# Optimization experiments

Measured on AMD Instinct MI355X. Metric: run time of the kernel, lower is better.

## Reference

```python
"""One inference step of a 2-layer interleaved hybrid decoder (GLA / gated short-conv), post-LN DeepNorm.

Layer i uses mixer (i mod 2): layer 0 = gated linear attention (GLA, chunked, per-token causal),
layer 1 = gated short convolution (y = W_out(B * conv3(C * h))). Each layer is followed by a dense
squared-ReLU MLP. Every sub-layer is merged as x <- LayerNorm(ALPHA * x + f(x)).

Inputs:
  x_prompt  (BATCH, SEQ, D_MODEL)          new sequences, positions 0..SEQ-1
  x_sample  (DEC_BATCH, DEC_SEQ, D_MODEL)  new tokens at positions PAST_LEN..PAST_LEN+DEC_SEQ-1
  state_gla (N_GLA, DEC_BATCH, GLA_HEADS, GLA_DK_HEAD, GLA_DV_HEAD)  GLA recurrent matrix state
  state_conv (N_CONV, DEC_BATCH, CONV_WIDTH-1, D_MODEL)             last 2 conv input rows
  weights (see setup_inputs)
Returns the tuple:
  y_prompt             (BATCH, SEQ, D_MODEL)
  y_sample             (DEC_BATCH, DEC_SEQ, D_MODEL)
  new_state_gla_prompt (N_GLA, BATCH, GLA_HEADS, GLA_DK_HEAD, GLA_DV_HEAD)
  new_state_gla_sample (N_GLA, DEC_BATCH, GLA_HEADS, GLA_DK_HEAD, GLA_DV_HEAD)
  new_state_conv_prompt (N_CONV, BATCH, CONV_WIDTH-1, D_MODEL)
  new_state_conv_sample (N_CONV, DEC_BATCH, CONV_WIDTH-1, D_MODEL)
"""
import jax, jax.numpy as jnp
from jax import lax

D_MODEL = 1024
BATCH = 8
SEQ = 2048
DEPTH = 2
DEC_BATCH = 128
DEC_SEQ = 4

N_MIXERS = 2
GLA_HEADS = 4
GLA_DK = D_MODEL // 2
GLA_DV = D_MODEL
GLA_DK_HEAD = GLA_DK // GLA_HEADS
GLA_DV_HEAD = GLA_DV // GLA_HEADS
GLA_GATE_RANK = 16
GLA_TAU = 16.0
GLA_CHUNK = 64
GLA_IN = 2 * GLA_DK + 2 * GLA_DV + GLA_GATE_RANK
CONV_WIDTH = 3
D_FF = 4 * D_MODEL
N_GLA = (DEPTH + 1) // 2
N_CONV = DEPTH // 2
ALPHA = (2 * DEPTH) ** 0.25
BETA = (8 * DEPTH) ** -0.25
LN_EPS = 1e-5
RMS_EPS = 1e-6


def layer_norm(x, g, b):
    xf = x.astype(jnp.float32)
    mu = jnp.mean(xf, axis=-1, keepdims=True)
    var = jnp.mean(jnp.square(xf - mu), axis=-1, keepdims=True)
    return ((xf - mu) * lax.rsqrt(var + LN_EPS) * g.astype(jnp.float32) + b.astype(jnp.float32)).astype(x.dtype)


def gla_core(q, k, v, g, s0):
    """q,k,g: (B,T,H,dk) f32 (g = log forget gate); v: (B,T,H,dv) f32; s0: (B,H,dk,dv) f32.
    S_t = diag(exp(g_t)) S_{t-1} + k_t^T v_t ;  o_t = q_t S_t  (chunks only block the exact recurrence)."""
    bsz, t, nh, dk = q.shape
    dv = v.shape[-1]
    c = GLA_CHUNK if t % GLA_CHUNK == 0 else t
    n = t // c

    def blk(a):
        return a.reshape(bsz, n, c, nh, a.shape[-1]).transpose(0, 3, 1, 2, 4)

    q, k, v, g = blk(q), blk(k), blk(v), blk(g)
    b = jnp.cumsum(g, axis=3)
    b_last = b[..., -1:, :]
    q_dec = q * jnp.exp(b)
    k_dec = k * jnp.exp(-b)
    causal = jnp.tril(jnp.ones((c, c), dtype=bool))
    scores = jnp.where(causal, jnp.einsum('bhnid,bhnjd->bhnij', q_dec, k_dec), 0.0)
    o_intra = jnp.einsum('bhnij,bhnjv->bhniv', scores, v)
    kv = jnp.einsum('bhncd,bhncv->nbhdv', k * jnp.exp(b_last - b), v)
    decay = jnp.exp(b_last[..., 0, :]).transpose(2, 0, 1, 3)

    def step(s, inp):
        dec, kv_n = inp
        return dec[..., None] * s + kv_n, s

    s_final, s_prev = lax.scan(step, s0, (decay, kv))
    o_inter = jnp.einsum('bhncd,nbhdv->bhncv', q_dec, s_prev)
    o = (o_intra + o_inter).transpose(0, 2, 3, 1, 4).reshape(bsz, t, nh, dv)
    return o, s_final


def gla_mixer(x, s0, w_in, w_gate_up, b_gate, norm_g, w_o):
    bsz, t, _ = x.shape
    proj = x @ w_in
    q, k, v, r, gl = jnp.split(proj, [GLA_DK, 2 * GLA_DK, 2 * GLA_DK + GLA_DV, 2 * GLA_DK + 2 * GLA_DV], axis=-1)
    log_a = jax.nn.log_sigmoid((gl @ w_gate_up + b_gate).astype(jnp.float32)) / GLA_TAU
    q = q.astype(jnp.float32).reshape(bsz, t, GLA_HEADS, GLA_DK_HEAD) * (GLA_DK_HEAD ** -0.5)
    k = k.astype(jnp.float32).reshape(bsz, t, GLA_HEADS, GLA_DK_HEAD)
    v = v.astype(jnp.float32).reshape(bsz, t, GLA_HEADS, GLA_DV_HEAD)
    g = log_a.reshape(bsz, t, GLA_HEADS, GLA_DK_HEAD)
    o, s = gla_core(q, k, v, g, s0.astype(jnp.float32))
    o = o * lax.rsqrt(jnp.mean(jnp.square(o), axis=-1, keepdims=True) + RMS_EPS) * norm_g.astype(jnp.float32)
    o = o.reshape(bsz, t, GLA_DV).astype(x.dtype) * jax.nn.silu(r)
    return o @ w_o, s.astype(s0.dtype)


def conv_mixer(x, buf, w_in, w_conv, w_out):
    t = x.shape[1]
    bg, cg, h = jnp.split(x @ w_in, 3, axis=-1)
    u = cg * h
    full = jnp.concatenate([buf.astype(u.dtype), u], axis=1)
    conv = full[:, 0:t, :] * w_conv[0]
    for i in range(1, CONV_WIDTH):
        conv = conv + full[:, i:i + t, :] * w_conv[i]
    return (bg * conv) @ w_out, full[:, -(CONV_WIDTH - 1):, :].astype(buf.dtype)


def mlp(x, w_up, w_down):
    return jnp.square(jax.nn.relu(x @ w_up)) @ w_down


def trunk(x, gla_states, conv_bufs, gla_w_in, gla_w_gate_up, gla_b_gate, gla_norm_g, gla_w_o,
          conv_w_in, conv_w_conv, conv_w_out, mlp_w_up, mlp_w_down, ln1_g, ln1_b, ln2_g, ln2_b):
    new_gla, new_conv = [], []
    for i in range(DEPTH):
        j = i // N_MIXERS
        if i % N_MIXERS == 0:
            h, s = gla_mixer(x, gla_states[j], gla_w_in[j], gla_w_gate_up[j], gla_b_gate[j], gla_norm_g[j], gla_w_o[j])
            new_gla.append(s)
        else:
            h, s = conv_mixer(x, conv_bufs[j], conv_w_in[j], conv_w_conv[j], conv_w_out[j])
            new_conv.append(s)
        x = layer_norm(ALPHA * x + h, ln1_g[i], ln1_b[i])
        x = layer_norm(ALPHA * x + mlp(x, mlp_w_up[i], mlp_w_down[i]), ln2_g[i], ln2_b[i])
    return x, jnp.stack(new_gla), jnp.stack(new_conv)


def setup_inputs(seed: int = 0) -> dict:
    key = jax.random.key(seed)
    ks = jax.random.split(key, 20)
    nrm = jax.random.normal
    f32 = jnp.float32
    return {
        "x_prompt": nrm(ks[0], (BATCH, SEQ, D_MODEL), f32),
        "x_sample": nrm(ks[1], (DEC_BATCH, DEC_SEQ, D_MODEL), f32),
        "state_gla": 0.5 * nrm(ks[2], (N_GLA, DEC_BATCH, GLA_HEADS, GLA_DK_HEAD, GLA_DV_HEAD), f32),
        "state_conv": nrm(ks[3], (N_CONV, DEC_BATCH, CONV_WIDTH - 1, D_MODEL), f32),
        "gla_w_in": nrm(ks[4], (N_GLA, D_MODEL, GLA_IN), f32) * D_MODEL ** -0.5,
        "gla_w_gate_up": nrm(ks[5], (N_GLA, GLA_GATE_RANK, GLA_DK), f32) * GLA_GATE_RANK ** -0.5,
        "gla_b_gate": 0.1 * nrm(ks[6], (N_GLA, GLA_DK), f32),
        "gla_norm_g": 1.0 + 0.01 * nrm(ks[7], (N_GLA, GLA_HEADS, GLA_DV_HEAD), f32),
        "gla_w_o": nrm(ks[8], (N_GLA, GLA_DV, D_MODEL), f32) * (GLA_DV ** -0.5 * BETA),
        "conv_w_in": nrm(ks[9], (N_CONV, D_MODEL, 3 * D_MODEL), f32) * D_MODEL ** -0.5,
        "conv_w_conv": nrm(ks[10], (N_CONV, CONV_WIDTH, D_MODEL), f32) * CONV_WIDTH ** -0.5,
        "conv_w_out": nrm(ks[11], (N_CONV, D_MODEL, D_MODEL), f32) * (D_MODEL ** -0.5 * BETA),
        "mlp_w_up": nrm(ks[12], (DEPTH, D_MODEL, D_FF), f32) * D_MODEL ** -0.5,
        "mlp_w_down": nrm(ks[13], (DEPTH, D_FF, D_MODEL), f32) * (D_FF ** -0.5 * BETA),
        "ln1_g": 1.0 + 0.01 * nrm(ks[14], (DEPTH, D_MODEL), f32),
        "ln1_b": 0.01 * nrm(ks[15], (DEPTH, D_MODEL), f32),
        "ln2_g": 1.0 + 0.01 * nrm(ks[16], (DEPTH, D_MODEL), f32),
        "ln2_b": 0.01 * nrm(ks[17], (DEPTH, D_MODEL), f32),
    }


def reference(x_prompt, x_sample, state_gla, state_conv, gla_w_in, gla_w_gate_up, gla_b_gate, gla_norm_g,
              gla_w_o, conv_w_in, conv_w_conv, conv_w_out, mlp_w_up, mlp_w_down, ln1_g, ln1_b, ln2_g, ln2_b):
    weights = (gla_w_in, gla_w_gate_up, gla_b_gate, gla_norm_g, gla_w_o, conv_w_in, conv_w_conv, conv_w_out,
               mlp_w_up, mlp_w_down, ln1_g, ln1_b, ln2_g, ln2_b)
    gla0 = jnp.zeros((N_GLA, BATCH, GLA_HEADS, GLA_DK_HEAD, GLA_DV_HEAD), state_gla.dtype)
    conv0 = jnp.zeros((N_CONV, BATCH, CONV_WIDTH - 1, D_MODEL), state_conv.dtype)
    y_prompt, gla_p, conv_p = trunk(x_prompt, gla0, conv0, *weights)
    y_sample, gla_s, conv_s = trunk(x_sample, state_gla, state_conv, *weights)
    return (y_prompt, y_sample, gla_p, gla_s, conv_p, conv_s)
```

## Files before the change

### kernel.hip

```cpp
#include <hip/hip_runtime.h>
#include <hip/hip_cooperative_groups.h>
#include <cstdio>
#include <cstdint>
namespace cg = cooperative_groups;
namespace pg8 {
#define PG8_LAS __attribute__((address_space(3)))
typedef unsigned short bf16_t;
typedef short bf16x8 __attribute__((ext_vector_type(8)));
typedef float f32x4 __attribute__((ext_vector_type(4)));
typedef unsigned u32x4 __attribute__((ext_vector_type(4)));
constexpr int BM = 256, BK = 64, HALF = 128, HTB = HALF * BK * 2  , STAGE_BYTES = 8 * HTB, NXCD = 8, WGM = 8;

__host__ __device__ __forceinline__ int lds_byte(int r, int c) { const int st = (r >> 4) * 2 + (c >> 5), rr = r & 15, cc = c & 31, ob = rr * 64 + cc * 2; return st * 1024 + (ob ^ (((ob >> 9) & 1) << 5)); }
__host__ __device__ __forceinline__ void stage_rc(int b, int& R, int& C) { const int st = b / 1024, sb = b % 1024, swz = sb ^ (((sb >> 9) & 1) << 5); R = (st >> 1) * 16 + swz / 64; C = (st & 1) * 32 + (swz % 64) / 2; }
__host__ __device__ __forceinline__ int perm32(int rho) { const int n = rho >> 4, i = rho & 15; return 8 * (i >> 2) + 4 * n + (i & 3); }

struct Unit { int pm, pn; };
struct Gemm { const bf16_t* A; const bf16_t* Bt; int M, N, K; };

struct StaticOrder {
    int nM, nN, nwg, G, c;
    __host__ __device__ void init(int M, int N, int G_, int c_) { nM = M / BM; nN = N / BM; nwg = nM * nN; G = G_; c = c_; }
    __host__ __device__ bool next(int i, Unit& u) const {
        const long L = (long)i * G + c; if (L >= nwg) return false;
// ... 197 lines not shown
#undef PG8_SB
#undef PG8_STAGE
#undef PG8_LDA
#undef PG8_LDB
#undef PG8_MMA
#undef PG8_WAIT_V
#undef PG8_WAIT_L
#undef PG8_BAR
#undef PG8_SCHED
}
}
#define LAS __attribute__((address_space(3)))
typedef unsigned short bf16;
typedef float f32x4 __attribute__((ext_vector_type(4)));
typedef short bf16x8 __attribute__((ext_vector_type(8)));
typedef unsigned v4u __attribute__((ext_vector_type(4)));
typedef unsigned v2u __attribute__((ext_vector_type(2)));

constexpr int NWAVES = 8, NT = NWAVES * 64;
constexpr int D = 1024, NP = 16384, NS = 512, M = NP + NS, FF = 4096, SEQ = 2048;
constexpr int GIN = 3088;
constexpr float ALPHA = 1.4142135623730951f, LN_EPS = 1e-5f, RMS_EPS = 1e-6f;
constexpr int LDS_BYTES = 147456, MISC_OFF = 131072 + 8192;
constexpr size_t O_Y = 0, O_GLAP = 17301504, O_GLAS = 18350080, O_CONVP = 35127296, O_CONVS = 35143680;
constexpr size_t MiB = 1u << 20;
constexpr size_t WS_WGIN = 1 * MiB, WS_WCIN = 7 * MiB, WS_WO = 13 * MiB, WS_WOUT = 15 * MiB, WS_WUP0 = 17 * MiB, WS_WUP1 = 25 * MiB, WS_WDN0 = 33 * MiB, WS_WDN1 = 41 * MiB;
constexpr size_t WS_R0 = 49 * MiB;
constexpr size_t WS_R1 = 82 * MiB;
constexpr size_t WS_QD = 115 * MiB, WS_KD = WS_QD + (size_t)M * 512 * 2, WS_KS = WS_KD + (size_t)M * 512 * 2, WS_V = WS_KS + (size_t)M * 512 * 2, WS_RS = WS_V + (size_t)M * 1024 * 2;
constexpr size_t WS_H = 115 * MiB;
static_assert(WS_RS + (size_t)M * 1024 * 2 <= 256 * MiB && WS_H + (size_t)M * FF * 2 <= 256 * MiB, "ws map");

__device__ __forceinline__ float bf2f(unsigned h) { return __uint_as_float(h << 16); }
__device__ __forceinline__ unsigned f2bf(float f) { unsigned u = __builtin_bit_cast(unsigned, f); return (u + 0x7fffu + ((u >> 16) & 1u)) >> 16; }
__device__ __forceinline__ unsigned pk2(float lo, float hi) { return f2bf(lo) | (f2bf(hi) << 16); }
__device__ __forceinline__ float wave_sum(float v) {
#pragma unroll
    for (int o = 1; o < 64; o <<= 1) v += __shfl_xor(v, o);
    return v;
}
#define LDS_WAIT() asm volatile("s_waitcnt lgkmcnt(0)" ::: "memory")

__device__ __forceinline__ void transpose_item(const float* W, int K, int N, int ld, bf16* WT, LAS float* scr, int item, int lane) {
    const int nblk = N / 32, kb = item / nblk, nb = item % nblk, k0 = 64 * kb, n0 = 32 * nb;
#pragma unroll 8
    for (int i = 0; i < 32; ++i) { const int kk = 2 * i + (lane >> 5); scr[kk * 33 + (lane & 31)] = W[(size_t)(k0 + kk) * ld + n0 + (lane & 31)]; }
    LDS_WAIT(); asm volatile("" ::: "memory");
    const int c = lane & 7;
#pragma unroll
    for (int j = 0; j < 4; ++j) { const int n = (lane >> 3) + 8 * j; const LAS float* s = scr + (8 * c) * 33 + n;
        v4u o; o.x = pk2(s[0 * 33], s[1 * 33]); o.y = pk2(s[2 * 33], s[3 * 33]); o.z = pk2(s[4 * 33], s[5 * 33]); o.w = pk2(s[6 * 33], s[7 * 33]);
        *(v4u*)(WT + (size_t)(n0 + n) * K + k0 + 8 * c) = o; }
    LDS_WAIT(); asm volatile("" ::: "memory");
}

template <bool OUT_F32>
__device__ __forceinline__ void ln_row(const float* zrow, const float* g, const float* bta, void* orow, int lane) {
    const f32x4* xr = (const f32x4*)zrow + lane;
    f32x4 v[4]; float s = 0.f;
#pragma unroll
    for (int j = 0; j < 4; ++j) { v[j] = xr[64 * j]; s += (v[j].x + v[j].y) + (v[j].z + v[j].w); }
    const float mean = wave_sum(s) * (1.f / D); float s2 = 0.f;
#pragma unroll
    for (int j = 0; j < 4; ++j) { v[j] = v[j] - mean; s2 += (v[j].x * v[j].x + v[j].y * v[j].y) + (v[j].z * v[j].z + v[j].w * v[j].w); }
    const float rstd = 1.f / sqrtf(wave_sum(s2) * (1.f / D) + LN_EPS);
#pragma unroll
    for (int j = 0; j < 4; ++j) { const f32x4 gg = ((const f32x4*)g)[lane + 64 * j], bb = ((const f32x4*)bta)[lane + 64 * j]; const f32x4 o = v[j] * rstd * gg + bb;
        if (OUT_F32) ((f32x4*)orow)[lane + 64 * j] = o;
        else { v2u w; w.x = pk2(o.x, o.y); w.y = pk2(o.z, o.w); ((v2u*)orow)[lane + 64 * j] = w; } }
}
__device__ __forceinline__ float logsig(float x) { return fminf(x, 0.f) - log1pf(expf(-fabsf(x))); }

__device__ __forceinline__ void gate_item(LAS unsigned char* lds, int item, const float* xp, const float* xs, const float* w_in, const float* w_up, const float* b_gate, float* Bc, int tid) {
    LAS float* Wgl = (LAS float*)lds;
    LAS float* gl = (LAS float*)(lds + 65536);
    const int R0 = item * 64; const bool samp = R0 >= NP;
    const float* xbase = samp ? xs + (size_t)(R0 - NP) * D : xp + (size_t)R0 * D;
    for (int e = tid; e < 1024 * 16; e += NT) Wgl[e] = w_in[(size_t)(e >> 4) * GIN + 3072 + (e & 15)];
    __syncthreads();
    {
        const int r = tid >> 3, t8 = tid & 7;
        f32x4 a0 = {0.f, 0.f, 0.f, 0.f}, a1 = a0, a2 = a0, a3 = a0;
        const float* xr = xbase + (size_t)r * D;
#pragma unroll 4
        for (int it = 0; it < 32; ++it) { const int k4 = (it * 8 + t8) * 4; const f32x4 xv = *(const f32x4*)(xr + k4);
#pragma unroll
            for (int kk = 0; kk < 4; ++kk) { const LAS f32x4* wr_ = (const LAS f32x4*)(Wgl + (k4 + kk) * 16); const float xe = xv[kk];
                a0 += wr_[0] * xe; a1 += wr_[1] * xe; a2 += wr_[2] * xe; a3 += wr_[3] * xe; } }
#pragma unroll
        for (int o = 1; o < 8; o <<= 1) {
#pragma unroll
            for (int e = 0; e < 4; ++e) { a0[e] += __shfl_xor(a0[e], o); a1[e] += __shfl_xor(a1[e], o); a2[e] += __shfl_xor(a2[e], o); a3[e] += __shfl_xor(a3[e], o); } }
        if (t8 == 0) { LAS f32x4* gp = (LAS f32x4*)(gl + r * 16); gp[0] = a0; gp[1] = a1; gp[2] = a2; gp[3] = a3; }
    }
    __syncthreads();
    {
        const int c = tid; float wu[16];
#pragma unroll
        for (int j = 0; j < 16; ++j) wu[j] = w_up[j * 512 + c];
        const float bg = b_gate[c]; float run = 0.f;
        for (int r = 0; r < 64; ++r) { const LAS f32x4* gp = (const LAS f32x4*)(gl + r * 16); float pre = bg;
#pragma unroll
            for (int q = 0; q < 4; ++q) { const f32x4 gv = gp[q]; pre += gv.x * wu[4 * q] + gv.y * wu[4 * q + 1] + gv.z * wu[4 * q + 2] + gv.w * wu[4 * q + 3]; }
            const float g = logsig(pre) * 0.0625f;
            if (samp && (r & 3) == 0) run = 0.f;
            run += g; Bc[(size_t)(R0 + r) * 512 + c] = run; }
    }
    __syncthreads();
}

#define MFMA16(a, b, c) __builtin_amdgcn_mfma_f32_16x16x32_bf16((a), (b), (c), 0, 0, 0)
__device__ __forceinline__ void gla_prompt_item(LAS unsigned char* lds, int item, const bf16* QD, const bf16* KD, const bf16* KS, const bf16* V, const float* Bc, bf16* OB, float* gla_p, int tid) {
    const int wid = __builtin_amdgcn_readfirstlane(tid >> 6), lane = tid & 63, l16 = lane & 15, quad = lane >> 4;
    const int s = item & 7, h = (item >> 3) & 3, b = item >> 5;
    LAS bf16* Vt = (LAS bf16*)lds;
    LAS bf16* KSt = (LAS bf16*)(lds + 4608);
    LAS bf16* Pb = (LAS bf16*)(lds + 23040);
    LAS bf16* St = (LAS bf16*)(lds + 32256);
    f32x4 S0 = {0.f, 0.f, 0.f, 0.f}, S1 = S0;
    const int ib = wid >> 1, jb0 = (wid & 1) * 2, vb = wid & 1;
    for (int n = 0; n < 32; ++n) {
        const size_t r0 = (size_t)b * SEQ + n * 64;
        { const int j = tid >> 3, c4 = (tid & 7) * 4;
          const v2u vv = *(const v2u*)(V + (r0 + j) * 1024 + h * 256 + s * 32 + c4);
          Vt[(c4 + 0) * 72 + j] = (bf16)(vv.x & 0xffffu); Vt[(c4 + 1) * 72 + j] = (bf16)(vv.x >> 16); Vt[(c4 + 2) * 72 + j] = (bf16)(vv.y & 0xffffu); Vt[(c4 + 3) * 72 + j] = (bf16)(vv.y >> 16);
          const int c16 = (tid & 7) * 16;
          const v4u k0 = *(const v4u*)(KS + (r0 + j) * 512 + h * 128 + c16), k1 = *(const v4u*)(KS + (r0 + j) * 512 + h * 128 + c16 + 8);
#pragma unroll
          for (int e = 0; e < 4; ++e) { KSt[(c16 + 2 * e) * 72 + j] = (bf16)(k0[e] & 0xffffu); KSt[(c16 + 2 * e + 1) * 72 + j] = (bf16)(k0[e] >> 16);
                                        KSt[(c16 + 8 + 2 * e) * 72 + j] = (bf16)(k1[e] & 0xffffu); KSt[(c16 + 8 + 2 * e + 1) * 72 + j] = (bf16)(k1[e] >> 16); }
          v2u w; w.x = pk2(S0[0], S0[1]); w.y = pk2(S0[2], S0[3]); *(LAS v2u*)(St + l16 * 136 + 16 * wid + quad * 4) = w;
          w.x = pk2(S1[0], S1[1]); w.y = pk2(S1[2], S1[3]); *(LAS v2u*)(St + (16 + l16) * 136 + 16 * wid + quad * 4) = w; }
        bf16x8 qa[4];
        { const bf16* qp = QD + (r0 + ib * 16 + l16) * 512 + h * 128 + quad * 8;
#pragma unroll
          for (int kk = 0; kk < 4; ++kk) qa[kk] = *(const bf16x8*)(qp + kk * 32);
#pragma unroll
          for (int jj = 0; jj < 2; ++jj) { const int jb = jb0 + jj; f32x4 p = {0.f, 0.f, 0.f, 0.f};
              const bf16* kp = KD + (r0 + jb * 16 + l16) * 512 + h * 128 + quad * 8;
#pragma unroll
              for (int kk = 0; kk < 4; ++kk) { const bf16x8 kb = *(const bf16x8*)(kp + kk * 32); p = MFMA16(qa[kk], kb, p); }
#pragma unroll
              for (int t = 0; t < 4; ++t) { const int i = ib * 16 + quad * 4 + t, jcol = jb * 16 + l16; Pb[i * 72 + jcol] = (bf16)f2bf(jcol <= i ? p[t] : 0.f); } } }
        __syncthreads();
        { f32x4 o = {0.f, 0.f, 0.f, 0.f};
#pragma unroll
          for (int kk = 0; kk < 2; ++kk) { const bf16x8 va = *(const LAS bf16x8*)(Vt + (vb * 16 + l16) * 72 + kk * 32 + quad * 8), pbv = *(const LAS bf16x8*)(Pb + (ib * 16 + l16) * 72 + kk * 32 + quad * 8); o = MFMA16(va, pbv, o); }
#pragma unroll
          for (int kk = 0; kk < 4; ++kk) { const bf16x8 sa = *(const LAS bf16x8*)(St + (vb * 16 + l16) * 136 + kk * 32 + quad * 8); o = MFMA16(sa, qa[kk], o); }
          v2u w; w.x = pk2(o[0], o[1]); w.y = pk2(o[2], o[3]);
          *(v2u*)(OB + (r0 + ib * 16 + l16) * 1024 + h * 256 + s * 32 + vb * 16 + quad * 4) = w; }
        { const f32x4 bl = *(const f32x4*)(Bc + (r0 + 63) * 512 + h * 128 + 16 * wid + quad * 4);
#pragma unroll
          for (int t = 0; t < 4; ++t) { const float dc = __expf(bl[t]); S0[t] *= dc; S1[t] *= dc; }
#pragma unroll
          for (int kk = 0; kk < 2; ++kk) { const bf16x8 ka = *(const LAS bf16x8*)(KSt + (16 * wid + l16) * 72 + kk * 32 + quad * 8);
              const bf16x8 v0 = *(const LAS bf16x8*)(Vt + l16 * 72 + kk * 32 + quad * 8), v1 = *(const LAS bf16x8*)(Vt + (16 + l16) * 72 + kk * 32 + quad * 8);
              S0 = MFMA16(ka, v0, S0); S1 = MFMA16(ka, v1, S1); } }
        __syncthreads();
    }
    float* sp = gla_p + ((size_t)(b * 4 + h) * 128 + 16 * wid + quad * 4) * 256 + s * 32 + l16;
#pragma unroll
    for (int t = 0; t < 4; ++t) { sp[(size_t)t * 256] = S0[t]; sp[(size_t)t * 256 + 16] = S1[t]; }
}

__device__ __forceinline__ void gla_sample_item(LAS unsigned char* lds, int item, const bf16* QD, const bf16* KD, const bf16* KS, const bf16* V, const float* Bc, const float* st_in, bf16* OB, float* gla_s, int tid) {
    LAS float* qf = (LAS float*)lds;
    LAS float* kdf = qf + 512;
    LAS float* ksf = kdf + 512;
    LAS float* decf = ksf + 512;
    LAS float* Pm = decf + 128;
// ... 91 lines not shown
    float w0[16], w1[16], w2[16];
    loadf16(wconv + c0, w0); loadf16(wconv + D + c0, w1); loadf16(wconv + 2 * D + c0, w2);
    v4u o0, o1;
#pragma unroll
    for (int e = 0; e < 4; ++e) {
        float r[4];
#pragma unroll
        for (int q = 0; q < 4; ++q) { const int i = 4 * e + q; r[q] = bgv[i] * (u0[i] * w0[i] + u1[i] * w1[i] + u2[i] * w2[i]); }
        if (e < 2) { o0[2 * e] = pk2(r[0], r[1]); o0[2 * e + 1] = pk2(r[2], r[3]); } else { o1[2 * (e - 2)] = pk2(r[0], r[1]); o1[2 * (e - 2) + 1] = pk2(r[2], r[3]); } }
    *(v4u*)(A3 + (size_t)row * D + c0) = o0; *(v4u*)(A3 + (size_t)row * D + c0 + 8) = o1;
    if (t >= T - 2) { float* sp = so + (size_t)(t - (T - 2)) * D + c0;
#pragma unroll
        for (int e = 0; e < 4; ++e) *(f32x4*)(sp + 4 * e) = (f32x4){u2[4 * e], u2[4 * e + 1], u2[4 * e + 2], u2[4 * e + 3]}; }
}

#define XB_TMO      128
#define XB_XCNT(j)  (256  + 64 * (j))
#define XB_XSUB(j)  (1280 + 64 * (j))
#define XB_XGEN(j)  (2304 + 64 * (j))
#define XB_TOP      3328
#define XB_TOPGEN   3392
#define XCD_BAR_WORDS 3456
#define XB_SPIN_CAP (1u << 18)

__device__ __forceinline__ unsigned xb_ld(unsigned* p)              { return __hip_atomic_load(p, __ATOMIC_RELAXED, __HIP_MEMORY_SCOPE_AGENT); }
__device__ __forceinline__ unsigned xb_add(unsigned* p, unsigned v) { return __hip_atomic_fetch_add(p, v, __ATOMIC_RELAXED, __HIP_MEMORY_SCOPE_AGENT); }
__device__ __forceinline__ unsigned xb_xcc_id() { return (unsigned)__builtin_amdgcn_s_getreg((3 << 11) | 20) & 0xFu; }
#define XB_SPIN(cond, bar) do { unsigned _sp = 0; while (cond) { __builtin_amdgcn_s_sleep(1); \
    if ((++_sp & 255u) == 0u) { if (xb_ld(&(bar)[XB_TMO])) break; if (_sp > XB_SPIN_CAP) { atomicAdd(&(bar)[XB_TMO], 1u); break; } } } } while (0)

struct XcdBarrier {
    unsigned* bar; unsigned x;
    volatile LAS unsigned* st;
};

__device__ __forceinline__ XcdBarrier xcd_barrier_post(unsigned* bar, volatile LAS unsigned* st) {
    XcdBarrier b; b.bar = bar; b.x = xb_xcc_id(); b.st = st;
    if (threadIdx.x == 0) (void)xb_add(&bar[XB_XCNT(b.x)], 1u);
    return b;
}
__device__ __forceinline__ void xcd_barrier_complete(unsigned* bar, unsigned x, unsigned& nloc, unsigned& nx) {
    const unsigned G = gridDim.x * gridDim.y * gridDim.z;
    unsigned sum, cnt, mine, sp = 0u;
    for (;;) {
        sum = 0u; cnt = 0u; mine = 0u;
#pragma unroll
        for (unsigned j = 0; j < 16; ++j) { const unsigned c = xb_ld(&bar[XB_XCNT(j)]); sum += c; cnt += (c > 0u) ? 1u : 0u; mine = (j == x) ? c : mine; }
        if (sum == G) break;
        __builtin_amdgcn_s_sleep(1);
        if ((++sp & 255u) == 0u) { if (xb_ld(&bar[XB_TMO])) break; if (sp > XB_SPIN_CAP) { atomicAdd(&bar[XB_TMO], 1u); break; } }
    }
    nloc = mine > 0u ? mine : 1u; nx = cnt > 0u ? cnt : 1u;
}

__device__ __forceinline__ void xcd_barrier(const XcdBarrier& b) {
    asm volatile("s_waitcnt vmcnt(0)" ::: "memory");
    __syncthreads();
    if (threadIdx.x == 0) {
        unsigned* bar = b.bar;
        __builtin_amdgcn_s_waitcnt(0);
        unsigned nloc = b.st[0], nx = b.st[1];
        if (nloc == 0u) { xcd_barrier_complete(bar, b.x, nloc, nx); b.st[0] = nloc; b.st[1] = nx; }
        const unsigned old = xb_add(&bar[XB_XSUB(b.x)], 1u);
        const unsigned gen = old / nloc;
        if (old + 1u == (gen + 1u) * nloc) {
            __builtin_amdgcn_fence(__ATOMIC_RELEASE, "agent");
            asm volatile("s_waitcnt vmcnt(0)" ::: "memory");
            const unsigned og = xb_add(&bar[XB_TOP], 1u);
            const unsigned tg = og / nx;
            if (og + 1u == (tg + 1u) * nx) xb_add(&bar[XB_TOPGEN], 1u);
            else XB_SPIN(xb_ld(&bar[XB_TOPGEN]) == tg, bar);
            __builtin_amdgcn_fence(__ATOMIC_ACQUIRE, "agent");
            xb_add(&bar[XB_XGEN(b.x)], 1u);
            asm volatile("s_waitcnt vmcnt(0)" ::: "memory");
        } else {
            XB_SPIN(xb_ld(&bar[XB_XGEN(b.x)]) == gen, bar);
            __builtin_amdgcn_fence(__ATOMIC_ACQUIRE, "agent");
            asm volatile("s_waitcnt vmcnt(0)" ::: "memory");
        }
    }
    __syncthreads();
}

struct Args { const float* in[18]; float* out; unsigned char* ws; };

__global__ void __launch_bounds__(NT, 2) mega_fwd(Args args) {
    extern __shared__ __attribute__((aligned(16))) unsigned char lds_raw[];
    LAS unsigned char* lds = (LAS unsigned char*)lds_raw;
    cg::grid_group grid = cg::this_grid();
    const int tid = threadIdx.x, lane = tid & 63, wave = __builtin_amdgcn_readfirstlane(tid >> 6);
    const int G = gridDim.x, bx = blockIdx.x;
    const int gw = bx * NWAVES + wave, NGW = G * NWAVES;
    unsigned char* ws = args.ws; float* out = args.out;
    const float *x_p = args.in[0], *x_s = args.in[1], *st_gla = args.in[2], *st_conv = args.in[3], *gla_w_in = args.in[4], *gla_w_up = args.in[5], *gla_bg = args.in[6], *gla_ng = args.in[7],
                *gla_w_o = args.in[8], *conv_w_in = args.in[9], *conv_w_conv = args.in[10], *conv_w_out = args.in[11], *mlp_up = args.in[12], *mlp_dn = args.in[13],
                *ln1_g = args.in[14], *ln1_b = args.in[15], *ln2_g = args.in[16], *ln2_b = args.in[17];
    bf16 *Wgin = (bf16*)(ws + WS_WGIN), *Wcin = (bf16*)(ws + WS_WCIN), *Wo = (bf16*)(ws + WS_WO), *Wout = (bf16*)(ws + WS_WOUT);
    bf16 *Wup0 = (bf16*)(ws + WS_WUP0), *Wup1 = (bf16*)(ws + WS_WUP1), *Wdn0 = (bf16*)(ws + WS_WDN0), *Wdn1 = (bf16*)(ws + WS_WDN1);
    bf16 *R0 = (bf16*)(ws + WS_R0), *R1 = (bf16*)(ws + WS_R1);
    float* Bc = (float*)(ws + WS_R1);
    bf16 *QD = (bf16*)(ws + WS_QD), *KD = (bf16*)(ws + WS_KD), *KS = (bf16*)(ws + WS_KS), *Vb = (bf16*)(ws + WS_V), *RS = (bf16*)(ws + WS_RS), *H = (bf16*)(ws + WS_H);
    float* Z = out + O_Y;
    volatile LAS unsigned* MISC = (volatile LAS unsigned*)(lds + MISC_OFF);
    if (tid < 32) MISC[tid] = 0u;
    unsigned* barw = (unsigned*)ws;
    if (bx == 0) for (int u = tid; u < XCD_BAR_WORDS; u += NT) __hip_atomic_store(barw + u, 0u, __ATOMIC_RELAXED, __HIP_MEMORY_SCOPE_AGENT);
    __syncthreads();

    {
        LAS float* scr = (LAS float*)(lds + wave * 16384);
        constexpr int I_GIN = (D / 64) * (3072 / 32), I_SQ = (D / 64) * (D / 32), I_UP = (D / 64) * (FF / 32), I_DN = (FF / 64) * (D / 32);
        constexpr int NITEMS = 2 * I_GIN + 2 * I_SQ + 2 * I_UP + 2 * I_DN;
        for (int it = gw; it < NITEMS; it += NGW) {
            int r = it;
            if (r < I_GIN) { transpose_item(gla_w_in, D, 3072, GIN, Wgin, scr, r, lane); continue; } r -= I_GIN;
            if (r < I_GIN) { transpose_item(conv_w_in, D, 3072, 3072, Wcin, scr, r, lane); continue; } r -= I_GIN;
            if (r < I_SQ) { transpose_item(gla_w_o, D, D, D, Wo, scr, r, lane); continue; } r -= I_SQ;
            if (r < I_SQ) { transpose_item(conv_w_out, D, D, D, Wout, scr, r, lane); continue; } r -= I_SQ;
            if (r < I_UP) { transpose_item(mlp_up, D, FF, FF, Wup0, scr, r, lane); continue; } r -= I_UP;
            if (r < I_UP) { transpose_item(mlp_up + (size_t)D * FF, D, FF, FF, Wup1, scr, r, lane); continue; } r -= I_UP;
            if (r < I_DN) { transpose_item(mlp_dn, FF, D, D, Wdn0, scr, r, lane); continue; } r -= I_DN;
            transpose_item(mlp_dn + (size_t)D * FF, FF, D, D, Wdn1, scr, r, lane);
        }
        for (int m = gw; m < M; m += NGW) {
            const float* xr = (m < NP) ? x_p + (size_t)m * D : x_s + (size_t)(m - NP) * D;
#pragma unroll
            for (int j = 0; j < 4; ++j) { const f32x4 v = ((const f32x4*)xr)[lane + 64 * j]; v2u w; w.x = pk2(v.x, v.y); w.y = pk2(v.z, v.w); ((v2u*)(R0 + (size_t)m * D))[lane + 64 * j] = w; }
        }
        __syncthreads();
        for (int it = bx; it < M / 64; it += G) gate_item(lds, it, x_p, x_s, gla_w_in, gla_w_up, gla_bg, Bc, tid);
    }
    grid.sync();
    const XcdBarrier xbar = xcd_barrier_post(barw, MISC + 8);
    { pg8::Gemm g{R0, Wgin, M, 3072, D}; pg8::StaticOrder S; S.init(M, 3072, G, bx);
      pg8::EpiGlaIn E{QD, KD, KS, Vb, RS, Bc};
      pg8::gemm_phase<pg8::EpiGlaIn, pg8::StaticOrder, true, true>(lds, g, S, E); }
    xcd_barrier(xbar);
    {
        for (int it = bx; it < 256; it += G) gla_prompt_item(lds, it, QD, KD, KS, Vb, Bc, R0, out + O_GLAP, tid);
        for (int it = bx; it < 512; it += G) gla_sample_item(lds, it, QD, KD, KS, Vb, Bc, st_gla, R0, out + O_GLAS, tid);
    }
    xcd_barrier(xbar);
    for (int m = gw; m < M; m += NGW) gnorm_row(R0 + (size_t)m * D, RS + (size_t)m * D, gla_ng, R1 + (size_t)m * D, lane);
    xcd_barrier(xbar);
    { pg8::Gemm g{R1, Wo, M, D, D}; pg8::StaticOrder S; S.init(M, D, G, bx);
      pg8::EpiResid E{Z, x_p, x_s, nullptr, ALPHA};
      pg8::gemm_phase<pg8::EpiResid, pg8::StaticOrder, true, true>(lds, g, S, E); }
    xcd_barrier(xbar);
    for (int m = gw; m < M; m += NGW) ln_row<false>(Z + (size_t)m * D, ln1_g, ln1_b, R0 + (size_t)m * D, lane);
    xcd_barrier(xbar);
    { pg8::Gemm g{R0, Wup0, M, FF, D}; pg8::StaticOrder S; S.init(M, FF, G, bx);
      pg8::EpiStore<1> E{H, FF};
      pg8::gemm_phase<pg8::EpiStore<1>, pg8::StaticOrder, true, true>(lds, g, S, E); }
    xcd_barrier(xbar);
    { pg8::Gemm g{H, Wdn0, M, D, FF}; pg8::StaticOrder S; S.init(M, D, G, bx);
      pg8::EpiResid E{Z, nullptr, nullptr, R0, ALPHA};
      pg8::gemm_phase<pg8::EpiResid, pg8::StaticOrder, true, true>(lds, g, S, E); }
    xcd_barrier(xbar);
    for (int m = gw; m < M; m += NGW) ln_row<false>(Z + (size_t)m * D, ln2_g, ln2_b, R0 + (size_t)m * D, lane);
    xcd_barrier(xbar);
    { pg8::Gemm g{R0, Wcin, M, 3072, D}; pg8::StaticOrder S; S.init(M, 3072, G, bx);
      pg8::EpiStore<0> E{H, 3072};
      pg8::gemm_phase<pg8::EpiStore<0>, pg8::StaticOrder, true, true>(lds, g, S, E); }
    xcd_barrier(xbar);
    for (int m = gw; m < M; m += NGW) conv_row(m, H, conv_w_conv, st_conv, R1, out, lane);
    xcd_barrier(xbar);
    { pg8::Gemm g{R1, Wout, M, D, D}; pg8::StaticOrder S; S.init(M, D, G, bx);
      pg8::EpiResid E{Z, nullptr, nullptr, R0, ALPHA};
      pg8::gemm_phase<pg8::EpiResid, pg8::StaticOrder, true, true>(lds, g, S, E); }
    xcd_barrier(xbar);
    for (int m = gw; m < M; m += NGW) ln_row<false>(Z + (size_t)m * D, ln1_g + D, ln1_b + D, R0 + (size_t)m * D, lane);
    xcd_barrier(xbar);
    { pg8::Gemm g{R0, Wup1, M, FF, D}; pg8::StaticOrder S; S.init(M, FF, G, bx);
      pg8::EpiStore<1> E{H, FF};
      pg8::gemm_phase<pg8::EpiStore<1>, pg8::StaticOrder, true, true>(lds, g, S, E); }
    xcd_barrier(xbar);
    { pg8::Gemm g{H, Wdn1, M, D, FF}; pg8::StaticOrder S; S.init(M, D, G, bx);
      pg8::EpiResid E{Z, nullptr, nullptr, R0, ALPHA};
      pg8::gemm_phase<pg8::EpiResid, pg8::StaticOrder, true, true>(lds, g, S, E); }
    xcd_barrier(xbar);
    for (int m = gw; m < M; m += NGW) ln_row<true>(Z + (size_t)m * D, ln2_g + D, ln2_b + D, Z + (size_t)m * D, lane);
}

extern "C" void kernel_launch(void* const* d_in, const int* in_sizes, int n_in, void* d_out, int out_size, void* d_ws, size_t ws_size, hipStream_t stream) {
    static int grid = 0;
    if (grid == 0) {
        if (n_in != 18 || out_size != 35405824 || ws_size < 256 * MiB) { fprintf(stderr, "kernel_launch: unexpected shapes (n_in %d out %d ws %zu)\n", n_in, out_size, ws_size); grid = -1; return; }
        int dev = 0, cus = 0, per_cu = 0;
        hipGetDevice(&dev); hipDeviceGetAttribute(&cus, hipDeviceAttributeMultiprocessorCount, dev);
        if (hipFuncSetAttribute((const void*)mega_fwd, hipFuncAttributeMaxDynamicSharedMemorySize, LDS_BYTES) != hipSuccess) { fprintf(stderr, "kernel_launch: hipFuncSetAttribute failed\n"); grid = -1; return; }
        if (hipOccupancyMaxActiveBlocksPerMultiprocessor(&per_cu, (const void*)mega_fwd, NT, LDS_BYTES) != hipSuccess || per_cu < 1) { fprintf(stderr, "kernel_launch: occupancy query failed (%d)\n", per_cu); (void)hipGetLastError(); per_cu = 1; }
        grid = cus * (per_cu > 1 ? 1 : per_cu);
    }
    if (grid < 0) return;
    Args a{};
    for (int i = 0; i < 18; ++i) a.in[i] = (const float*)d_in[i];
    a.out = (float*)d_out; a.ws = (unsigned char*)d_ws;
    void* kargs[] = {&a};
    hipError_t e = hipLaunchCooperativeKernel((const void*)mega_fwd, dim3(grid), dim3(NT), kargs, LDS_BYTES, stream);
    if (e != hipSuccess) fprintf(stderr, "kernel_launch: cooperative launch failed: %s (grid %d)\n", hipGetErrorString(e), grid);
}
```

Measured before the change: 1.678 ms.

## Add skinny split-K GEMM path for decode rows, batch gate-projection loads

Splits every GEMM phase so the 512 decode-sample rows go through a dedicated skinny MFMA path (64x128 tiles, register-direct loads, split-K into four fp32 partial buffers for the D-output GEMMs), while the big 256-tile GEMM runs only over prompt rows. Residual add and LayerNorm for sample rows now sum the split-K partials inside a new ln_row_sample routine. This avoids padding the small decode batch into large tiles and gives more parallel work units for the narrow-N GEMMs. Separately, the gate-projection inner loop now issues 16 global loads up front before its FMAs to hide latency. The cost is extra partial-sum traffic and more register pressure.

```diff
diff --git a/kernel.hip b/kernel.hip
--- a/kernel.hip
+++ b/kernel.hip
@@ -303,11 +303,18 @@
         const int r = tid >> 3, t8 = tid & 7;
         f32x4 a0 = {0.f, 0.f, 0.f, 0.f}, a1 = a0, a2 = a0, a3 = a0;
         const float* xr = xbase + (size_t)r * D;
-#pragma unroll 4
-        for (int it = 0; it < 32; ++it) { const int k4 = (it * 8 + t8) * 4; const f32x4 xv = *(const f32x4*)(xr + k4);
-#pragma unroll
-            for (int kk = 0; kk < 4; ++kk) { const LAS f32x4* wr_ = (const LAS f32x4*)(Wgl + (k4 + kk) * 16); const float xe = xv[kk];
-                a0 += wr_[0] * xe; a1 += wr_[1] * xe; a2 += wr_[2] * xe; a3 += wr_[3] * xe; } }
+#pragma unroll
+        for (int hb = 0; hb < 2; ++hb) {
+            f32x4 xv[16];
+#pragma unroll
+            for (int it = 0; it < 16; ++it) xv[it] = *(const f32x4*)(xr + ((hb * 16 + it) * 8 + t8) * 4);
+            __builtin_amdgcn_sched_barrier(0);
+#pragma unroll
+            for (int it = 0; it < 16; ++it) { const int k4 = ((hb * 16 + it) * 8 + t8) * 4;
+#pragma unroll
+                for (int kk = 0; kk < 4; ++kk) { const LAS f32x4* wr_ = (const LAS f32x4*)(Wgl + (k4 + kk) * 16); const float xe = xv[it][kk];
+                    a0 += wr_[0] * xe; a1 += wr_[1] * xe; a2 += wr_[2] * xe; a3 += wr_[3] * xe; } }
+        }
 #pragma unroll
         for (int o = 1; o < 8; o <<= 1) {
 #pragma unroll
@@ -565,6 +572,91 @@
     __syncthreads();
 }
 
+
+constexpr size_t WS_ZP = 247 * MiB;
+template <class Epi>
+__device__ __forceinline__ void skinny_unit(const bf16* A, const bf16* Bt, int K, int k0, int k1, int tm, int tn, const Epi& E, int tid) {
+    const int wid = __builtin_amdgcn_readfirstlane(tid >> 6), lane = tid & 63, l16 = lane & 15, quad = lane >> 4, wr = wid >> 2, wc = wid & 3;
+    const bf16* ap = A + (size_t)(tm * 64 + wr * 32 + l16) * K + quad * 8;
+    const bf16* bp = Bt + (size_t)(tn * 128 + wc * 32 + l16) * K + quad * 8;
+    const size_t r16 = (size_t)16 * K;
+    f32x4 acc[2][2];
+#pragma unroll
+    for (int mi = 0; mi < 2; ++mi) { acc[mi][0] = (f32x4){0.f, 0.f, 0.f, 0.f}; acc[mi][1] = (f32x4){0.f, 0.f, 0.f, 0.f}; }
+    for (int k = k0; k < k1; k += 256) {
+        bf16x8 a[8][2], b[8][2];
+#pragma unroll
+        for (int q = 0; q < 8; ++q) { a[q][0] = *(const bf16x8*)(ap + k + q * 32); a[q][1] = *(const bf16x8*)(ap + r16 + k + q * 32);
+                                      b[q][0] = *(const bf16x8*)(bp + k + q * 32); b[q][1] = *(const bf16x8*)(bp + r16 + k + q * 32); }
+        __builtin_amdgcn_sched_barrier(0);
+#pragma unroll
+        for (int q = 0; q < 8; ++q)
+#pragma unroll
+            for (int mi = 0; mi < 2; ++mi)
+#pragma unroll
+                for (int ni = 0; ni < 2; ++ni) acc[mi][ni] = MFMA16(b[q][ni], a[q][mi], acc[mi][ni]);
+        __builtin_amdgcn_sched_barrier(0);
+    }
+#pragma unroll
+    for (int mi = 0; mi < 2; ++mi)
+#pragma unroll
+        for (int ni = 0; ni < 2; ++ni) E(tm * 64 + wr * 32 + mi * 16 + l16, tn * 128 + wc * 32 + ni * 16 + quad * 4, acc[mi][ni]);
+}
+template <int ACT> struct SkStore { bf16* O; int ldc;
+    __device__ __forceinline__ void operator()(int row, int col, f32x4 v) const {
+        if (ACT == 1) {
+#pragma unroll
+            for (int e = 0; e < 4; ++e) { const float a = fmaxf(v[e], 0.f); v[e] = a * a; } }
+        v2u w; w.x = pk2(v[0], v[1]); w.y = pk2(v[2], v[3]); *(v2u*)(O + (size_t)(NP + row) * ldc + col) = w; } };
+struct SkPartial { float* ZP;
+    __device__ __forceinline__ void operator()(int row, int col, f32x4 v) const { *(f32x4*)(ZP + (size_t)row * D + col) = v; } };
+struct SkGlaIn { bf16 *QD, *KD, *KS, *V, *RS; const float* Bc;
+    __device__ __forceinline__ void operator()(int row, int col, f32x4 v) const {
+        const size_t g = (size_t)NP + row; v2u w;
+        if (col < 1024) { const int cl = col & 511; const f32x4 b0 = *(const f32x4*)(Bc + g * 512 + cl);
+            if (col < 512) {
+#pragma unroll
+                for (int e = 0; e < 4; ++e) v[e] = v[e] * 0.08838834764831845f * __expf(b0[e]);
+                w.x = pk2(v[0], v[1]); w.y = pk2(v[2], v[3]); *(v2u*)(QD + g * 512 + cl) = w;
+            } else { const f32x4 l0 = *(const f32x4*)(Bc + (g | 3) * 512 + cl); f32x4 sv;
+#pragma unroll
+                for (int e = 0; e < 4; ++e) { sv[e] = v[e] * __expf(l0[e] - b0[e]); v[e] = v[e] * __expf(-b0[e]); }
+                w.x = pk2(v[0], v[1]); w.y = pk2(v[2], v[3]); *(v2u*)(KD + g * 512 + cl) = w;
+                w.x = pk2(sv[0], sv[1]); w.y = pk2(sv[2], sv[3]); *(v2u*)(KS + g * 512 + cl) = w; }
+        } else if (col < 2048) { w.x = pk2(v[0], v[1]); w.y = pk2(v[2], v[3]); *(v2u*)(V + g * 1024 + (col - 1024)) = w; }
+        else {
+#pragma unroll
+            for (int e = 0; e < 4; ++e) v[e] = v[e] / (1.f + __expf(-v[e]));
+            w.x = pk2(v[0], v[1]); w.y = pk2(v[2], v[3]); *(v2u*)(RS + g * 1024 + (col - 2048)) = w; } } };
+template <class Epi>
+__device__ __forceinline__ void skinny_phase(const bf16* A, const bf16* Bt, int N, int K, const Epi& E, int bx, int G, int tid) {
+    const int ntn = N / 128, nu = 8 * ntn;
+    for (int u = bx; u < nu; u += G) skinny_unit(A, Bt, K, 0, K, u / ntn, u % ntn, E, tid);
+}
+__device__ __forceinline__ void skinny_phase_split(const bf16* A, const bf16* Bt, int K, float* ZP, int bx, int G, int tid) {
+    const int nu = 8 * 8 * 4, kq = K / 4;
+    for (int u = bx; u < nu; u += G) { const int sp = u & 3, t = u >> 2; SkPartial E{ZP + (size_t)sp * NS * D}; skinny_unit(A, Bt, K, sp * kq, (sp + 1) * kq, t >> 3, t & 7, E, tid); }
+}
+template <bool OUT_F32, bool RES_F32>
+__device__ __forceinline__ void ln_row_sample(const float* ZP, int rs, const void* res, const float* g, const float* bta, void* orow, int lane) {
+    f32x4 v[4]; float s = 0.f;
+#pragma unroll
+    for (int j = 0; j < 4; ++j) { const int c4 = lane + 64 * j; f32x4 r;
+        if (RES_F32) r = ((const f32x4*)res)[c4];
+        else { const v2u w = ((const v2u*)res)[c4]; r = (f32x4){bf2f(w.x & 0xffffu), bf2f(w.x >> 16), bf2f(w.y & 0xffffu), bf2f(w.y >> 16)}; }
+        const f32x4* zp = (const f32x4*)(ZP + (size_t)rs * D) + c4;
+        v[j] = r * ALPHA + ((zp[0] + zp[(size_t)NS * D / 4]) + (zp[(size_t)2 * NS * D / 4] + zp[(size_t)3 * NS * D / 4]));
+        s += (v[j].x + v[j].y) + (v[j].z + v[j].w); }
+    const float mean = wave_sum(s) * (1.f / D); float s2 = 0.f;
+#pragma unroll
+    for (int j = 0; j < 4; ++j) { v[j] = v[j] - mean; s2 += (v[j].x * v[j].x + v[j].y * v[j].y) + (v[j].z * v[j].z + v[j].w * v[j].w); }
+    const float rstd = 1.f / sqrtf(wave_sum(s2) * (1.f / D) + LN_EPS);
+#pragma unroll
+    for (int j = 0; j < 4; ++j) { const f32x4 gg = ((const f32x4*)g)[lane + 64 * j], bb = ((const f32x4*)bta)[lane + 64 * j]; const f32x4 o = v[j] * rstd * gg + bb;
+        if (OUT_F32) ((f32x4*)orow)[lane + 64 * j] = o;
+        else { v2u w; w.x = pk2(o.x, o.y); w.y = pk2(o.z, o.w); ((v2u*)orow)[lane + 64 * j] = w; } }
+}
+
 struct Args { const float* in[18]; float* out; unsigned char* ws; };
 
 __global__ void __launch_bounds__(NT, 2) mega_fwd(Args args) {
@@ -583,7 +675,7 @@
     bf16 *R0 = (bf16*)(ws + WS_R0), *R1 = (bf16*)(ws + WS_R1);
     float* Bc = (float*)(ws + WS_R1);
     bf16 *QD = (bf16*)(ws + WS_QD), *KD = (bf16*)(ws + WS_KD), *KS = (bf16*)(ws + WS_KS), *Vb = (bf16*)(ws + WS_V), *RS = (bf16*)(ws + WS_RS), *H = (bf16*)(ws + WS_H);
-    float* Z = out + O_Y;
+    float* Z = out + O_Y; float* ZP = (float*)(ws + WS_ZP);
     volatile LAS unsigned* MISC = (volatile LAS unsigned*)(lds + MISC_OFF);
     if (tid < 32) MISC[tid] = 0u;
     unsigned* barw = (unsigned*)ws;
@@ -615,7 +707,8 @@
     }
     grid.sync();
     const XcdBarrier xbar = xcd_barrier_post(barw, MISC + 8);
-    { pg8::Gemm g{R0, Wgin, M, 3072, D}; pg8::StaticOrder S; S.init(M, 3072, G, bx);
+    skinny_phase(R0 + (size_t)NP * D, Wgin, 3072, D, SkGlaIn{QD, KD, KS, Vb, RS, Bc}, bx, G, tid);
+    { pg8::Gemm g{R0, Wgin, NP, 3072, D}; pg8::StaticOrder S; S.init(NP, 3072, G, bx);
       pg8::EpiGlaIn E{QD, KD, KS, Vb, RS, Bc};
       pg8::gemm_phase<pg8::EpiGlaIn, pg8::StaticOrder, true, true>(lds, g, S, E); }
     xcd_barrier(xbar);
@@ -626,43 +719,54 @@
     xcd_barrier(xbar);
     for (int m = gw; m < M; m += NGW) gnorm_row(R0 + (size_t)m * D, RS + (size_t)m * D, gla_ng, R1 + (size_t)m * D, lane);
     xcd_barrier(xbar);
-    { pg8::Gemm g{R1, Wo, M, D, D}; pg8::StaticOrder S; S.init(M, D, G, bx);
+    skinny_phase_split(R1 + (size_t)NP * D, Wo, D, ZP, bx, G, tid);
+    { pg8::Gemm g{R1, Wo, NP, D, D}; pg8::StaticOrder S; S.init(NP, D, G, bx);
       pg8::EpiResid E{Z, x_p, x_s, nullptr, ALPHA};
       pg8::gemm_phase<pg8::EpiResid, pg8::StaticOrder, true, true>(lds, g, S, E); }
     xcd_barrier(xbar);
-    for (int m = gw; m < M; m += NGW) ln_row<false>(Z + (size_t)m * D, ln1_g, ln1_b, R0 + (size_t)m * D, lane);
-    xcd_barrier(xbar);
-    { pg8::Gemm g{R0, Wup0, M, FF, D}; pg8::StaticOrder S; S.init(M, FF, G, bx);
+    for (int m = gw; m < M; m += NGW) { if (m < NP) ln_row<false>(Z + (size_t)m * D, ln1_g, ln1_b, R0 + (size_t)m * D, lane);
+        else ln_row_sample<false, true>(ZP, m - NP, x_s + (size_t)(m - NP) * D, ln1_g, ln1_b, R0 + (size_t)m * D, lane); }
+    xcd_barrier(xbar);
+    skinny_phase(R0 + (size_t)NP * D, Wup0, FF, D, SkStore<1>{H, FF}, bx, G, tid);
+    { pg8::Gemm g{R0, Wup0, NP, FF, D}; pg8::StaticOrder S; S.init(NP, FF, G, bx);
       pg8::EpiStore<1> E{H, FF};
       pg8::gemm_phase<pg8::EpiStore<1>, pg8::StaticOrder, true, true>(lds, g, S, E); }
     xcd_barrier(xbar);
-    { pg8::Gemm g{H, Wdn0, M, D, FF}; pg8::StaticOrder S; S.init(M, D, G, bx);
+    skinny_phase_split(H + (size_t)NP * FF, Wdn0, FF, ZP, bx, G, tid);
+    { pg8::Gemm g{H, Wdn0, NP, D, FF}; pg8::StaticOrder S; S.init(NP, D, G, bx);
       pg8::EpiResid E{Z, nullptr, nullptr, R0, ALPHA};
       pg8::gemm_phase<pg8::EpiResid, pg8::StaticOrder, true, true>(lds, g, S, E); }
     xcd_barrier(xbar);
-    for (int m = gw; m < M; m += NGW) ln_row<false>(Z + (size_t)m * D, ln2_g, ln2_b, R0 + (size_t)m * D, lane);
-    xcd_barrier(xbar);
-    { pg8::Gemm g{R0, Wcin, M, 3072, D}; pg8::StaticOrder S; S.init(M, 3072, G, bx);
+    for (int m = gw; m < M; m += NGW) { if (m < NP) ln_row<false>(Z + (size_t)m * D, ln2_g, ln2_b, R0 + (size_t)m * D, lane);
+        else ln_row_sample<false, false>(ZP, m - NP, R0 + (size_t)m * D, ln2_g, ln2_b, R0 + (size_t)m * D, lane); }
+    xcd_barrier(xbar);
+    skinny_phase(R0 + (size_t)NP * D, Wcin, 3072, D, SkStore<0>{H, 3072}, bx, G, tid);
+    { pg8::Gemm g{R0, Wcin, NP, 3072, D}; pg8::StaticOrder S; S.init(NP, 3072, G, bx);
       pg8::EpiStore<0> E{H, 3072};
       pg8::gemm_phase<pg8::EpiStore<0>, pg8::StaticOrder, true, true>(lds, g, S, E); }
     xcd_barrier(xbar);
     for (int m = gw; m < M; m += NGW) conv_row(m, H, conv_w_conv, st_conv, R1, out, lane);
     xcd_barrier(xbar);
-    { pg8::Gemm g{R1, Wout, M, D, D}; pg8::StaticOrder S; S.init(M, D, G, bx);
+    skinny_phase_split(R1 + (size_t)NP * D, Wout, D, ZP, bx, G, tid);
+    { pg8::Gemm g{R1, Wout, NP, D, D}; pg8::StaticOrder S; S.init(NP, D, G, bx);
       pg8::EpiResid E{Z, nullptr, nullptr, R0, ALPHA};
       pg8::gemm_phase<pg8::EpiResid, pg8::StaticOrder, true, true>(lds, g, S, E); }
     xcd_barrier(xbar);
-    for (int m = gw; m < M; m += NGW) ln_row<false>(Z + (size_t)m * D, ln1_g + D, ln1_b + D, R0 + (size_t)m * D, lane);
-    xcd_barrier(xbar);
-    { pg8::Gemm g{R0, Wup1, M, FF, D}; pg8::StaticOrder S; S.init(M, FF, G, bx);
+    for (int m = gw; m < M; m += NGW) { if (m < NP) ln_row<false>(Z + (size_t)m * D, ln1_g + D, ln1_b + D, R0 + (size_t)m * D, lane);
+        else ln_row_sample<false, false>(ZP, m - NP, R0 + (size_t)m * D, ln1_g + D, ln1_b + D, R0 + (size_t)m * D, lane); }
+    xcd_barrier(xbar);
+    skinny_phase(R0 + (size_t)NP * D, Wup1, FF, D, SkStore<1>{H, FF}, bx, G, tid);
+    { pg8::Gemm g{R0, Wup1, NP, FF, D}; pg8::StaticOrder S; S.init(NP, FF, G, bx);
       pg8::EpiStore<1> E{H, FF};
       pg8::gemm_phase<pg8::EpiStore<1>, pg8::StaticOrder, true, true>(lds, g, S, E); }
     xcd_barrier(xbar);
-    { pg8::Gemm g{H, Wdn1, M, D, FF}; pg8::StaticOrder S; S.init(M, D, G, bx);
+    skinny_phase_split(H + (size_t)NP * FF, Wdn1, FF, ZP, bx, G, tid);
+    { pg8::Gemm g{H, Wdn1, NP, D, FF}; pg8::StaticOrder S; S.init(NP, D, G, bx);
       pg8::EpiResid E{Z, nullptr, nullptr, R0, ALPHA};
       pg8::gemm_phase<pg8::EpiResid, pg8::StaticOrder, true, true>(lds, g, S, E); }
     xcd_barrier(xbar);
-    for (int m = gw; m < M; m += NGW) ln_row<true>(Z + (size_t)m * D, ln2_g + D, ln2_b + D, Z + (size_t)m * D, lane);
+    for (int m = gw; m < M; m += NGW) { if (m < NP) ln_row<true>(Z + (size_t)m * D, ln2_g + D, ln2_b + D, Z + (size_t)m * D, lane);
+        else ln_row_sample<true, false>(ZP, m - NP, R0 + (size_t)m * D, ln2_g + D, ln2_b + D, Z + (size_t)m * D, lane); }
 }
 
 extern "C" void kernel_launch(void* const* d_in, const int* in_sizes, int n_in, void* d_out, int out_size, void* d_ws, size_t ws_size, hipStream_t stream) {
```

New measurement: 1.648 ms. Within noise of the previous version (-1.8%).
